# Optimization experiments

Measured on AMD Instinct MI355X. Metric: run time of the kernel, lower is better.

The kernel has to match this reference:

```python
"""Hybrid decoder block: parallel head groups (Hymba-style) of FoX forgetting attention and xLSTM mLSTM,
then a SwiGLU FFN, then a Gemma-3n-style gated per-layer input embedding.

Inputs:  x (BATCH, SEQ, D_MODEL) float32, p (DEPTH, BATCH, SEQ, PLE_DIM) float32, per-layer weights stacked on a leading DEPTH axis.
Output:  (BATCH, SEQ, D_MODEL).
"""
import jax, jax.numpy as jnp
from jax import lax
import numpy as np

D_MODEL = 2048
BATCH = 4
SEQ = 4096
DEPTH = 1

PLE_DIM = 256
ATTN_HEADS = 8
ATTN_HEAD_DIM = 128
ATTN_BLOCK = 128
MLSTM_HEADS = 4
MLSTM_QK_DIM = 128
MLSTM_V_DIM = 256
MLSTM_CHUNK = 64
CONV_WIDTH = 4
ATTN_WIDTH = ATTN_HEADS * ATTN_HEAD_DIM
MLSTM_QK_WIDTH = MLSTM_HEADS * MLSTM_QK_DIM
MLSTM_WIDTH = MLSTM_HEADS * MLSTM_V_DIM
MIX_WIDTH = ATTN_WIDTH + MLSTM_WIDTH
D_FF = -(-8 * D_MODEL // (3 * 256)) * 256
IN_WIDTHS = (ATTN_WIDTH, ATTN_WIDTH, ATTN_WIDTH, ATTN_HEADS,
             MLSTM_QK_WIDTH, MLSTM_QK_WIDTH, MLSTM_WIDTH, MLSTM_HEADS, MLSTM_HEADS, MLSTM_WIDTH)
IN_COLS = sum(IN_WIDTHS)
EPS = 1e-6


def rms_norm(u, w):
    uf = u.astype(jnp.float32)
    y = uf * lax.rsqrt(jnp.mean(uf * uf, axis=-1, keepdims=True) + EPS)
    return y.astype(u.dtype) * w


def causal_dwconv(u, w, b):
    K, C = w.shape
    out = lax.conv_general_dilated(u, w[:, None, :], window_strides=(1,), padding=[(K - 1, 0)],
                                   dimension_numbers=('NWC', 'WIO', 'NWC'), feature_group_count=C)
    return out + b


def forgetting_attention(q, k, v, logf):
    B, S, H, d = q.shape
    q = q.transpose(0, 2, 1, 3)
    k = k.transpose(0, 2, 1, 3)
    v = v.transpose(0, 2, 1, 3)
    c = jnp.cumsum(logf, axis=1).transpose(0, 2, 1)
    kpos = jnp.arange(S)
    scale = d ** -0.5

    def block(bi):
        start = bi * ATTN_BLOCK
        qb = lax.dynamic_slice_in_dim(q, start, ATTN_BLOCK, axis=2)
        cb = lax.dynamic_slice_in_dim(c, start, ATTN_BLOCK, axis=2)
        s = jnp.einsum('bhqd,bhkd->bhqk', qb, k).astype(jnp.float32) * scale
        s = s + cb[..., :, None] - c[..., None, :]
        qpos = start + jnp.arange(ATTN_BLOCK)
        s = jnp.where(kpos[None, :] <= qpos[:, None], s, -jnp.inf)
        pr = jax.nn.softmax(s, axis=-1).astype(v.dtype)
        return jnp.einsum('bhqk,bhkd->bhqd', pr, v)

    o = lax.map(block, jnp.arange(S // ATTN_BLOCK))
    return o.transpose(1, 0, 3, 2, 4).reshape(B, S, H * d)


def mlstm_chunkwise(q, k, v, i_pre, logf):
    B, H, S, dk = q.shape
    dv = v.shape[-1]
    L = MLSTM_CHUNK
    NC = S // L
    qc = jnp.moveaxis(q.reshape(B, H, NC, L, dk), 2, 0)
    kc = jnp.moveaxis(k.reshape(B, H, NC, L, dk), 2, 0)
    vc = jnp.moveaxis(v.reshape(B, H, NC, L, dv), 2, 0)
    ic = jnp.moveaxis(i_pre.reshape(B, H, NC, L), 2, 0)
    fc = jnp.moveaxis(logf.reshape(B, H, NC, L), 2, 0)
    causal = jnp.tril(jnp.ones((L, L), dtype=bool))

    def step(carry, xs):
        C, n, m = carry
        qt, kt, vt, it, ft = xs
        b = jnp.cumsum(ft, axis=-1)
        D = b[..., :, None] - b[..., None, :] + it[..., None, :]
        D = jnp.where(causal, D, -jnp.inf)
        inter = b + m[..., None]
        m_t = jnp.maximum(inter, jnp.max(D, axis=-1))
        w_intra = jnp.exp(D - m_t[..., None])
        w_inter = jnp.exp(inter - m_t)
        s_qk = jnp.einsum('bhtd,bhsd->bhts', qt, kt) * w_intra
        num = jnp.einsum('bhts,bhsv->bhtv', s_qk, vt) + w_inter[..., None] * jnp.einsum('bhvd,bhtd->bhtv', C, qt)
        den = jnp.sum(s_qk, axis=-1) + w_inter * jnp.einsum('bhd,bhtd->bht', n, qt)
        h = num / jnp.maximum(jnp.abs(den), jnp.exp(-m_t))[..., None]
        bL = b[..., -1]
        g = bL[..., None] - b + it
        m_new = jnp.maximum(bL + m, jnp.max(g, axis=-1))
        ws = jnp.exp(g - m_new[..., None])
        wc = jnp.exp(bL + m - m_new)
        C_new = wc[..., None, None] * C + jnp.einsum('bhs,bhsv,bhsd->bhvd', ws, vt, kt)
        n_new = wc[..., None] * n + jnp.einsum('bhs,bhsd->bhd', ws, kt)
        return (C_new, n_new, m_new), h

    init = (jnp.zeros((B, H, dv, dk), jnp.float32), jnp.zeros((B, H, dk), jnp.float32), jnp.zeros((B, H), jnp.float32))
    _, hs = lax.scan(step, init, (qc, kc, vc, ic, fc))
    return jnp.moveaxis(hs, 0, 2).reshape(B, H, S, dv)


def setup_inputs(seed: int = 0) -> dict:
    key = jax.random.key(seed)
    ks = jax.random.split(key, 24)
    f32 = jnp.float32

    def nrm(k, shape, scale):
        return jax.random.normal(k, shape, f32) * scale

    def gain(k, shape):
        return 1.0 + 0.01 * jax.random.normal(k, shape, f32)

    return {
        'x': nrm(ks[0], (BATCH, SEQ, D_MODEL), 1.0),
        'p': nrm(ks[1], (DEPTH, BATCH, SEQ, PLE_DIM), 1.0),
        'w_norm_mix': gain(ks[2], (DEPTH, D_MODEL)),
        'w_in': nrm(ks[3], (DEPTH, D_MODEL, IN_COLS), D_MODEL ** -0.5),
        'fox_f_bias': jnp.linspace(1.0, 5.0, ATTN_HEADS, dtype=f32)[None, :] + nrm(ks[4], (DEPTH, ATTN_HEADS), 0.1),
        'q_norm_w': gain(ks[5], (DEPTH, ATTN_HEAD_DIM)),
        'k_norm_w': gain(ks[6], (DEPTH, ATTN_HEAD_DIM)),
        'mlstm_conv_w': nrm(ks[7], (DEPTH, CONV_WIDTH, 2 * MLSTM_QK_WIDTH), CONV_WIDTH ** -0.5),
        'mlstm_conv_b': nrm(ks[8], (DEPTH, 2 * MLSTM_QK_WIDTH), 0.01),
        'mlstm_i_bias': nrm(ks[9], (DEPTH, MLSTM_HEADS), 0.1),
        'mlstm_f_bias': jnp.linspace(3.0, 6.0, MLSTM_HEADS, dtype=f32)[None, :] + nrm(ks[10], (DEPTH, MLSTM_HEADS), 0.1),
        'mlstm_out_norm_w': gain(ks[11], (DEPTH, MLSTM_WIDTH)),
        'w_out': nrm(ks[12], (DEPTH, MIX_WIDTH, D_MODEL), MIX_WIDTH ** -0.5),
        'w_norm_ffn': gain(ks[13], (DEPTH, D_MODEL)),
        'w_ffn_gate': nrm(ks[14], (DEPTH, D_MODEL, D_FF), D_MODEL ** -0.5),
        'w_ffn_up': nrm(ks[15], (DEPTH, D_MODEL, D_FF), D_MODEL ** -0.5),
        'w_ffn_down': nrm(ks[16], (DEPTH, D_FF, D_MODEL), D_FF ** -0.5),
        'w_norm_ple': gain(ks[17], (DEPTH, D_MODEL)),
        'w_ple_gate': nrm(ks[18], (DEPTH, D_MODEL, D_MODEL), D_MODEL ** -0.5),
        'w_ple_proj': nrm(ks[19], (DEPTH, PLE_DIM, D_MODEL), PLE_DIM ** -0.5),
        'w_ple_post_norm': gain(ks[20], (DEPTH, D_MODEL)),
    }


def reference(x, p, w_norm_mix, w_in, fox_f_bias, q_norm_w, k_norm_w, mlstm_conv_w, mlstm_conv_b,
              mlstm_i_bias, mlstm_f_bias, mlstm_out_norm_w, w_out, w_norm_ffn, w_ffn_gate, w_ffn_up,
              w_ffn_down, w_norm_ple, w_ple_gate, w_ple_proj, w_ple_post_norm):
    B, S, _ = x.shape
    f32 = jnp.float32
    split_points = np.cumsum(IN_WIDTHS)[:-1].tolist()
    for i in range(DEPTH):
        h = rms_norm(x, w_norm_mix[i])
        proj = h @ w_in[i]
        aq, ak, av, af, mq, mk, mv, mi, mf, mo = jnp.split(proj, split_points, axis=-1)

        aq = rms_norm(aq.reshape(B, S, ATTN_HEADS, ATTN_HEAD_DIM), q_norm_w[i])
        ak = rms_norm(ak.reshape(B, S, ATTN_HEADS, ATTN_HEAD_DIM), k_norm_w[i])
        av = av.reshape(B, S, ATTN_HEADS, ATTN_HEAD_DIM)
        a_logf = jax.nn.log_sigmoid(af.astype(f32) + fox_f_bias[i].astype(f32))
        attn_out = forgetting_attention(aq, ak, av, a_logf)

        mqk = jax.nn.silu(causal_dwconv(jnp.concatenate([mq, mk], axis=-1), mlstm_conv_w[i], mlstm_conv_b[i]))
        mq, mk = jnp.split(mqk, 2, axis=-1)
        mq = mq.reshape(B, S, MLSTM_HEADS, MLSTM_QK_DIM).transpose(0, 2, 1, 3).astype(f32) * (MLSTM_QK_DIM ** -0.5)
        mk = mk.reshape(B, S, MLSTM_HEADS, MLSTM_QK_DIM).transpose(0, 2, 1, 3).astype(f32)
        mv = mv.reshape(B, S, MLSTM_HEADS, MLSTM_V_DIM).transpose(0, 2, 1, 3).astype(f32)
        m_i = (mi.astype(f32) + mlstm_i_bias[i].astype(f32)).transpose(0, 2, 1)
        m_logf = jax.nn.log_sigmoid(mf.astype(f32) + mlstm_f_bias[i].astype(f32)).transpose(0, 2, 1)
        ht = mlstm_chunkwise(mq, mk, mv, m_i, m_logf)
        ht = rms_norm(ht.transpose(0, 2, 1, 3), jnp.ones((), f32)).reshape(B, S, MLSTM_WIDTH)
        mlstm_out = (ht.astype(x.dtype) * mlstm_out_norm_w[i]) * jax.nn.sigmoid(mo)

        x = x + jnp.concatenate([attn_out, mlstm_out], axis=-1) @ w_out[i]

        h2 = rms_norm(x, w_norm_ffn[i])
        x = x + (jax.nn.silu(h2 @ w_ffn_gate[i]) * (h2 @ w_ffn_up[i])) @ w_ffn_down[i]

        gate = jax.nn.sigmoid(rms_norm(x, w_norm_ple[i]) @ w_ple_gate[i])
        e = rms_norm(p[i] @ w_ple_proj[i], w_ple_post_norm[i])
        x = x + gate * e
    return x
```

## Files before the change

### kernel.hip

```cpp
#include <hip/hip_runtime.h>
#include <hip/hip_cooperative_groups.h>
#include <hip/hip_bf16.h>
#include <cstdio>
#include <cstdint>
namespace cg = cooperative_groups;

constexpr int NB = 4, SEQ = 4096, DM = 2048, MROWS = NB * SEQ;
constexpr int PLE = 256, AH = 8, MH = 4, DFF = 5632, INC = 6160;
constexpr int PROJ_LD = 6144, NIN = 6400;
constexpr int PC_AQ = 0, PC_AK = 1024, PC_AV = 2048, PC_MQ = 3072, PC_MK = 3584, PC_MV = 4096, PC_MO = 5120;
constexpr float EPS = 1e-6f;
constexpr float LOG2E = 1.4426950408889634f;

typedef unsigned short bf16_t;
typedef float f32x4 __attribute__((ext_vector_type(4)));
typedef float f32x2 __attribute__((ext_vector_type(2)));
typedef unsigned u32x4 __attribute__((ext_vector_type(4)));
typedef unsigned u32x2 __attribute__((ext_vector_type(2)));
typedef __bf16 bf16x2_t __attribute__((ext_vector_type(2)));
__device__ __forceinline__ unsigned cvtpk2(float lo, float hi) { f32x2 v = {lo, hi}; bf16x2_t b = __builtin_convertvector(v, bf16x2_t); return __builtin_bit_cast(unsigned, b); }
__device__ __forceinline__ float bflo(unsigned w) { return __uint_as_float(w << 16); }
__device__ __forceinline__ float bfhi(unsigned w) { return __uint_as_float(w & 0xffff0000u); }
__device__ __forceinline__ float sigmoidf_(float x) { return __builtin_amdgcn_rcpf(1.f + __expf(-x)); }
namespace pg8 {
// ... 412 lines not shown
        else { linScale(p0, p1, __builtin_amdgcn_exp2f(ar - m2row)); linFinish(p0, p1, l_reg, pa0, pa1, pa2, pa3); }               \
        SBAR(); pv_tile<BUF>(o, vb0, pa0, pa1, pa2, pa3); SBAR();                                                                 \
        VMW(); SWRITE_H((BUF) ^ 1);                                                                                               \
        __syncthreads(); } while (0)
    for (int t = 0; t < NT; t += 2) { STEP(t, 0, false); STEP(t + 1, 1, true); }
    { float lv = l_reg; if constexpr (MODE == 1) lv = fmaxf(fabsf(l_reg), cur.aux[AUX_MEXP + qlo + r32]);
      if (hi == 0) li_l[r32] = lv; }
    asm volatile("s_waitcnt lgkmcnt(0)" ::: "memory");
    float rli[16];
#pragma unroll
    for (int r = 0; r < 16; ++r) rli[r] = __builtin_amdgcn_rcpf(li_l[crow(r, hi)]);
    bf16* Ow = cur.O + (size_t)(qlo) * Pitch<MODE>::op;
#pragma unroll
    for (int r = 0; r < 16; ++r) { const int orow = crow(r, hi);
#pragma unroll
        for (int d0 = 0; d0 < 4; ++d0) { const float v = o[d0][r] * rli[r];
            const float vn = __shfl_xor(v, 1);
            if ((r32 & 1) == 0) *(unsigned*)(Ow + (unsigned)(orow * Pitch<MODE>::op + d0 * 32 + r32)) = cvtpk(v, vn); } }
    asm volatile("s_waitcnt lgkmcnt(0)" ::: "memory");
#undef RESC
#undef KBASE
#undef STEP
}
#undef ROWK
#undef ROWV
#undef VMW
#undef VMWN
#undef SLOAD_H
#undef SWRITE_HK
#undef SWRITE_HV
#undef SWRITE_H
#undef SBAR
#undef KSWZ
}
#define LAS __attribute__((address_space(3)))
#define GAS __attribute__((address_space(1)))
#define RLX_AGENT __ATOMIC_RELAXED, __HIP_MEMORY_SCOPE_AGENT
#define XB_TMO      128
#define XB_XCNT(j)  (256  + 64 * (j))
#define XB_XSUB(j)  (1280 + 64 * (j))
#define XB_XGEN(j)  (2304 + 64 * (j))
#define XB_TOP      3328
#define XB_TOPGEN   3392
#define XCD_BAR_WORDS 3456
#define XB_SPIN_CAP (1u << 18)

// ... 50 lines not shown
        } else {
            XB_SPIN(xb_ld(&bar[XB_XGEN(b.x)]) == gen, bar);
            __builtin_amdgcn_fence(__ATOMIC_ACQUIRE, "agent");
            asm volatile("s_waitcnt vmcnt(0)" ::: "memory");
        }
    }
    __syncthreads();
}
constexpr int NWAVES = 8, NTHREADS = NWAVES * 64;
constexpr int LDS_BYTES = 131072 + 4096;
static_assert(fa::LDS_BYTES <= 131072, "attention scratch fits the ring region");
constexpr size_t MiB = 1u << 20;
constexpr size_t WS_SS = 0;
constexpr size_t WS_BAR = 512 * 1024;
constexpr size_t WS_G = 1 * MiB;
constexpr size_t WS_CK = 2 * MiB;
constexpr size_t WS_A2 = 2 * MiB + 512 * 1024, WS_M2 = WS_A2 + 256 * 1024, WS_MEXP = WS_M2 + 256 * 1024, WS_AREF = WS_MEXP + 256 * 1024;
static_assert((WS_MEXP - WS_M2) / 4 == fa::AUX_MEXP && (WS_AREF - WS_M2) / 4 == fa::AUX_AREF, "aux offsets");
constexpr size_t WS_WIN = 4 * MiB, WS_WO = 29 * MiB, WS_WGU = 37 * MiB, WS_WD = 81 * MiB, WS_WPG = 103 * MiB, WS_WPP = 111 * MiB;
constexpr size_t WS_R1 = 112 * MiB;
constexpr size_t WS_R2 = 304 * MiB;
constexpr size_t WS_R3 = 368 * MiB;
constexpr size_t WS_HB = WS_R3, WS_MQ = WS_R3 + 32 * MiB, WS_MK = WS_R3 + 48 * MiB;
constexpr size_t WS_ERAW = 432 * MiB, WS_END = 496 * MiB;

struct Args {
    const float *x, *p, *w_norm_mix, *w_in, *fox_f_bias, *q_norm_w, *k_norm_w, *conv_w, *conv_b, *mi_bias, *mf_bias, *out_norm_w, *w_out, *w_norm_ffn,
                *w_gate, *w_up, *w_down, *w_norm_ple, *w_ple_gate, *w_ple_proj, *w_ple_post;
    float* out; unsigned char* ws;
};

__device__ __forceinline__ float wave_sum(float v) {
#pragma unroll
    for (int o = 1; o < 64; o <<= 1) v += __shfl_xor(v, o);
    return v;
}
__device__ __forceinline__ int win_src_col(int d) {
    if (d < 3072) return d;
    if (d < 5120) return d + 8;
    if (d < 6144) return d + 16;
    if (d < 6152) return 3072 + (d - 6144);
    if (d < 6160) return 5128 + (d - 6152);
    return -1;
}
struct TItem { const float* src4; const float* kw; bf16_t* dst; int ld, K; };
__device__ __forceinline__ TItem p0_item(const Args& A, int it, int lane) {
    constexpr int I_IN = (DM / 64) * (NIN / 32), I_O = (DM / 64) * (DM / 32), I_GU = (DM / 64) * (2 * DFF / 32), I_D = (DFF / 64) * (DM / 32), I_PG = I_O;
// ... 106 lines not shown
    __syncthreads();
    float base = incl - run;
    for (int w = 0; w < wid; ++w) base += red[w];
    if (fox) {
        float* CK = (float*)(A.ws + WS_CK) + (size_t)(b * AH + h) * SEQ + 8 * tid;
#pragma unroll
        for (int i = 0; i < 8; ++i) CK[i] = -(base + lf[i]) * 11.313708498984761f;
    } else {
        const float ib = A.mi_bias[h];
        float a[8], lm[8]; float rm = -__builtin_inff();
#pragma unroll
        for (int i = 0; i < 8; ++i) { a[i] = (Gp[i * 16 + 8 + h] + ib) - (base + lf[i]); rm = fmaxf(rm, a[i]); lm[i] = rm; }
        float im = rm;
#pragma unroll
        for (int o = 1; o < 64; o <<= 1) { const float t = __shfl_up(im, o); if (lane >= o) im = fmaxf(im, t); }
        if (lane == 63) red[8 + wid] = im;
        __syncthreads();
        float ex = __shfl_up(im, 1); if (lane == 0) ex = -__builtin_inff();
        for (int w = 0; w < wid; ++w) ex = fmaxf(ex, red[8 + w]);
        const size_t o0 = (size_t)(b * MH + h) * SEQ + 8 * tid;
        float* A2 = (float*)(A.ws + WS_A2) + o0; float* M2 = (float*)(A.ws + WS_M2) + o0; float* ME = (float*)(A.ws + WS_MEXP) + o0;
#pragma unroll
        for (int i = 0; i < 8; ++i) { const float Mt = fmaxf(0.f, fmaxf(ex, lm[i])); A2[i] = a[i] * LOG2E; M2[i] = Mt * LOG2E; ME[i] = expf(-((base + lf[i]) + Mt)); }
        float tm = rm; tm = fmaxf(tm, __shfl_xor(tm, 1)); tm = fmaxf(tm, __shfl_xor(tm, 2)); tm = fmaxf(tm, __shfl_xor(tm, 4));
        if ((lane & 7) == 0) ((float*)(A.ws + WS_AREF))[(b * MH + h) * SEQ + (tid >> 3)] = tm * LOG2E;
    }
}
__device__ __forceinline__ void unpack8(const u32x4 w, float (&f)[8]) { f[0] = bflo(w.x); f[1] = bfhi(w.x); f[2] = bflo(w.y); f[3] = bfhi(w.y); f[4] = bflo(w.z); f[5] = bfhi(w.z); f[6] = bflo(w.w); f[7] = bfhi(w.w); }
__device__ __forceinline__ u32x4 pack8f(const float (&f)[8]) { u32x4 w; w.x = cvtpk2(f[0], f[1]); w.y = cvtpk2(f[2], f[3]); w.z = cvtpk2(f[4], f[5]); w.w = cvtpk2(f[6], f[7]); return w; }
__device__ __forceinline__ void qk_norm_rows(const Args& A, int gw, int NGW, int lane) {
    bf16_t* PROJ = (bf16_t*)(A.ws + WS_R1);
    const int d0 = (8 * lane) & 127;
    float qw[8], kw[8];
#pragma unroll
    for (int i = 0; i < 8; ++i) { qw[i] = A.q_norm_w[d0 + i]; kw[i] = A.k_norm_w[d0 + i]; }
    for (int m = gw; m < MROWS; m += NGW) {
        bf16_t* p = PROJ + (size_t)m * PROJ_LD + 8 * lane;
        u32x4 raw[4];
#pragma unroll
        for (int j = 0; j < 4; ++j) raw[j] = *(const u32x4*)(p + 512 * j);
#pragma unroll
        for (int j = 0; j < 4; ++j) { float f[8]; unpack8(raw[j], f); float s = 0.f;
#pragma unroll
            for (int i = 0; i < 8; ++i) s += f[i] * f[i];
            s += __shfl_xor(s, 1); s += __shfl_xor(s, 2); s += __shfl_xor(s, 4); s += __shfl_xor(s, 8);
            const float rs = 1.f / sqrtf(s * (1.f / 128.f) + EPS);
#pragma unroll
            for (int i = 0; i < 8; ++i) f[i] = f[i] * rs * (j < 2 ? qw[i] : kw[i]);
// ... 1 lines not shown
    }
}
template <int KPART> __device__ __forceinline__ void mconv_rows(const Args& A, int gw, int NGW, int lane) {
    const bf16_t* PROJ = (const bf16_t*)(A.ws + WS_R1) + (KPART ? PC_MK : PC_MQ) + 8 * lane;
    bf16_t* OUT = (bf16_t*)(A.ws + (KPART ? WS_MK : WS_MQ)) + 8 * lane;
    const int c0 = KPART * 512 + 8 * lane, hh = lane >> 4;
    float w[4][8], bb[8];
#pragma unroll
    for (int j = 0; j < 4; ++j)
#pragma unroll
        for (int i = 0; i < 8; ++i) w[j][i] = A.conv_w[j * 1024 + c0 + i];
#pragma unroll
    for (int i = 0; i < 8; ++i) bb[i] = A.conv_b[c0 + i];
    for (int m = gw; m < MROWS; m += NGW) {
        const int t = m & (SEQ - 1), b = m / SEQ;
        float acc[8];
#pragma unroll
        for (int i = 0; i < 8; ++i) acc[i] = bb[i];
#pragma unroll
        for (int j = 0; j < 4; ++j) { if (t - 3 + j >= 0) { float f[8]; unpack8(*(const u32x4*)(PROJ + (size_t)(m - 3 + j) * PROJ_LD), f);
#pragma unroll
                for (int i = 0; i < 8; ++i) acc[i] = fmaf(w[j][i], f[i], acc[i]); } }
        float sc;
        if (KPART) { const int bh = b * MH + hh; sc = exp2f(((const float*)(A.ws + WS_A2))[(size_t)bh * SEQ + t] - ((const float*)(A.ws + WS_AREF))[bh * SEQ + (t >> 6)]); }
        else sc = 0.08838834764831845f;
#pragma unroll
        for (int i = 0; i < 8; ++i) acc[i] = acc[i] * sigmoidf_(acc[i]) * sc;
        *(u32x4*)(OUT + (size_t)m * 512) = pack8f(acc);
    }
}
__device__ __forceinline__ void mlstm_out_rows(const Args& A, int gw, int NGW, int lane) {
    const bf16_t* HB = (const bf16_t*)(A.ws + WS_HB) + 16 * lane;
    const bf16_t* MO = (const bf16_t*)(A.ws + WS_R1) + PC_MO + 16 * lane;
    bf16_t* MIX = (bf16_t*)(A.ws + WS_R2) + 1024 + 16 * lane;
    float ow[16];
#pragma unroll
    for (int i = 0; i < 16; ++i) ow[i] = A.out_norm_w[16 * lane + i];
    for (int m = gw; m < MROWS; m += NGW) {
        float h[16], g[16];
        { float f[8]; unpack8(*(const u32x4*)(HB + (size_t)m * 1024), f);
#pragma unroll
          for (int i = 0; i < 8; ++i) h[i] = f[i];
          unpack8(*(const u32x4*)(HB + (size_t)m * 1024 + 8), f);
#pragma unroll
          for (int i = 0; i < 8; ++i) h[8 + i] = f[i];
          unpack8(*(const u32x4*)(MO + (size_t)m * PROJ_LD), f);
#pragma unroll
          for (int i = 0; i < 8; ++i) g[i] = f[i];
          unpack8(*(const u32x4*)(MO + (size_t)m * PROJ_LD + 8), f);
#pragma unroll
          for (int i = 0; i < 8; ++i) g[8 + i] = f[i]; }
        float s = 0.f;
#pragma unroll
        for (int i = 0; i < 16; ++i) s += h[i] * h[i];
        s += __shfl_xor(s, 1); s += __shfl_xor(s, 2); s += __shfl_xor(s, 4); s += __shfl_xor(s, 8);
        const float rs = 1.f / sqrtf(s * (1.f / 256.f) + EPS);
        float o[8];
#pragma unroll
        for (int i = 0; i < 8; ++i) o[i] = h[i] * rs * ow[i] * sigmoidf_(g[i]);
        *(u32x4*)(MIX + (size_t)m * DM) = pack8f(o);
#pragma unroll
        for (int i = 0; i < 8; ++i) o[i] = h[8 + i] * rs * ow[8 + i] * sigmoidf_(g[8 + i]);
        *(u32x4*)(MIX + (size_t)m * DM + 8) = pack8f(o);
    }
}
__device__ __forceinline__ fa::BlockRef p3_mblock(const Args& A, int w, int i) {
    const int x = w & 15, g = w >> 4; fa::BlockRef r; const int b = g / MH, h = g % MH; const size_t row0 = (size_t)b * SEQ;
    r.Q = (const fa::bf16*)(A.ws + WS_MQ) + row0 * 512 + h * 128; r.K = (const fa::bf16*)(A.ws + WS_MK) + row0 * 512 + h * 128;
    r.V = (const fa::bf16*)(A.ws + WS_R1) + row0 * PROJ_LD + PC_MV + h * 256 + i * 128; r.O = (fa::bf16*)(A.ws + WS_HB) + row0 * 1024 + h * 256 + i * 128;
    r.aux = (const float*)(A.ws + WS_M2) + (size_t)g * SEQ; r.P0 = x * 256; return r;
}
__device__ __forceinline__ fa::BlockRef p3_fblock(const Args& A, int w, int i) {
    const int x = w & 15, g = w >> 4; fa::BlockRef r; const int bh = 2 * g + i, b = bh / AH, h = bh % AH; const size_t row0 = (size_t)b * SEQ;
    const fa::bf16* PROJ = (const fa::bf16*)(A.ws + WS_R1) + row0 * PROJ_LD + h * 128;
    r.Q = PROJ + PC_AQ; r.K = PROJ + PC_AK; r.V = PROJ + PC_AV; r.O = (fa::bf16*)(A.ws + WS_R2) + row0 * DM + h * 128;
    r.aux = (const float*)(A.ws + WS_CK) + (size_t)bh * SEQ; r.P0 = (15 - x) * 256; return r;
}

#ifndef ONLY
#define ONLY -1
#endif
#ifndef REP0
#define REP0 1
#endif
#ifndef REP1
#define REP1 1
#endif
#ifndef REP3
#define REP3 1
#endif
#ifndef REP6
#define REP6 1
#endif
#ifndef REP2B
#define REP2B 1
#endif
#ifndef REP4
#define REP4 1
#endif
// ... 14 lines not shown
__device__ __forceinline__ Args load_args() {
#if defined(__HIP_DEVICE_COMPILE__)
    const __attribute__((address_space(4))) Args* ap = (const __attribute__((address_space(4))) Args*)__builtin_amdgcn_kernarg_segment_ptr();
    asm volatile("" : "+s"(ap));
    Args a = *ap;
#define FX(f) a.f = as_global(a.f)
    FX(x); FX(p); FX(w_norm_mix); FX(w_in); FX(fox_f_bias); FX(q_norm_w); FX(k_norm_w); FX(conv_w); FX(conv_b); FX(mi_bias); FX(mf_bias); FX(out_norm_w); FX(w_out); FX(w_norm_ffn);
    FX(w_gate); FX(w_up); FX(w_down); FX(w_norm_ple); FX(w_ple_gate); FX(w_ple_proj); FX(w_ple_post); FX(out); FX(ws);
#undef FX
    return a;
#else
    return Args{};
#endif
}
#define ARGS() load_args()
__global__ void __launch_bounds__(NTHREADS, 2) fwd_megakernel(Args Aunused) {
    extern __shared__ __attribute__((aligned(16))) unsigned char lds[];
    cg::grid_group grid = cg::this_grid();
    LAS unsigned char* ldsl = (LAS unsigned char*)lds;
    const int G = gridDim.x, bx = blockIdx.x, NGW = G * NWAVES;
#define LANEVARS() int tid_ = threadIdx.x; asm volatile("" : "+v"(tid_)); const int lane = tid_ & 63, wave = __builtin_amdgcn_readfirstlane(tid_ >> 6), gw = bx * NWAVES + wave; (void)lane; (void)gw

    if (threadIdx.x < 16) ((volatile LAS unsigned*)(ldsl + 131072))[threadIdx.x] = 0u;
    { unsigned* bw = (unsigned*)(ARGS().ws + WS_BAR); if (bx == 0) for (int i = threadIdx.x; i < XCD_BAR_WORDS; i += NTHREADS) bw[i] = 0u; }
    __syncthreads();
    PH(0) for (int rep = 0; rep < REP0; ++rep) { const Args A = ARGS(); LANEVARS(); p0_prologue(A, ldsl, gw, NGW, lane, wave); }
    grid.sync();
    XcdBarrier xbar = xcd_barrier_post((unsigned*)(ARGS().ws + WS_BAR), (volatile LAS unsigned*)(ldsl + 131072));
#define GRID_BAR() xcd_barrier(xbar)
    for (int rep = 0; rep < XSYNC; ++rep) GRID_BAR();
    PH(1) { const Args A = ARGS(); gate_cols(A, ldsl, bx, G); }
    PH(1) for (int rep = 0; rep < REP1; ++rep) { const Args A = ARGS(); unsigned char* ws = A.ws;
        pg8::Gemm g{(const bf16_t*)(ws + WS_R2), (const bf16_t*)(ws + WS_WIN), MROWS, PROJ_LD, DM}; pg8::StaticOrder S; S.init(MROWS, PROJ_LD, G, bx);
        pg8::EpiProj E{(bf16_t*)(ws + WS_R1), (const float*)(ws + WS_SS) + 3 * MROWS};
        pg8::gemm_phase<pg8::EpiProj, pg8::StaticOrder, true, true>(ldsl, g, S, E);
    }
    PH(10) { const Args A = ARGS(); unsigned char* ws = A.ws; float* SS = (float*)(ws + WS_SS);
        pg8::Gemm g{(const bf16_t*)(ws + WS_R3), (const bf16_t*)(ws + WS_WPP), MROWS, DM, PLE}; pg8::StaticOrder S; S.init(MROWS, DM, G, bx);
        pg8::EpiE E{(bf16_t*)(ws + WS_ERAW), SS};
        pg8::gemm_phase<pg8::EpiE, pg8::StaticOrder, true, true>(ldsl, g, S, E);
    }
    GRID_BAR();
    PH(2) for (int rep = 0; rep < REP2A; ++rep) { const Args A = ARGS(); for (int v = bx; v < NB * AH + NB * MH; v += G) { scan_sequence(A, v, (LAS float*)ldsl); __syncthreads(); } }
    PH(2) { const Args A = ARGS(); LANEVARS(); qk_norm_rows(A, gw, NGW, lane); }
    PH(2) for (int rep = 0; rep < REP2A; ++rep) { const Args A = ARGS(); LANEVARS(); mconv_rows<0>(A, gw, NGW, lane); }
    GRID_BAR();
    PH(2) for (int rep = 0; rep < REP2B; ++rep) { const Args A = ARGS(); LANEVARS(); mconv_rows<1>(A, gw, NGW, lane); }
    GRID_BAR();
    PH(3) for (int rep = 0; rep < REP3; ++rep) for (int w = bx; w < 256; w += G) { const Args A = ARGS();
        fa::Seam S;
#ifndef NO_M1
        { fa::BlockRef c = p3_mblock(A, w, 0); fa::attn_prime<1>(c, (char*)lds, S);
#pragma nounroll
          for (int i = 0; i < 2; ++i) { const fa::BlockRef n = p3_mblock(A, w, 1); fa::attn_block<1>(c, n, (char*)lds, S); c = n; } }
        asm volatile("s_waitcnt vmcnt(0)" ::: "memory"); __syncthreads();
#endif
#ifndef NO_M0
        { fa::BlockRef c = p3_fblock(A, w, 0); fa::attn_prime<0>(c, (char*)lds, S);
#pragma nounroll
          for (int i = 0; i < 2; ++i) { const fa::BlockRef n = p3_fblock(A, w, 1); fa::attn_block<0>(c, n, (char*)lds, S); c = n; } }
#endif
        asm volatile("s_waitcnt vmcnt(0)" ::: "memory");
        __syncthreads();
    }
    GRID_BAR();
    PH(4) for (int rep = 0; rep < REP4; ++rep) { const Args A = ARGS(); LANEVARS(); mlstm_out_rows(A, gw, NGW, lane); }
    GRID_BAR();
    PH(5) for (int rep = 0; rep < REP5; ++rep) { const Args A = ARGS(); unsigned char* ws = A.ws; float* SS = (float*)(ws + WS_SS);
        pg8::Gemm g{(const bf16_t*)(ws + WS_R2), (const bf16_t*)(ws + WS_WO), MROWS, DM, DM}; pg8::StaticOrder S; S.init(MROWS, DM, G, bx);
        pg8::EpiRes<false> E{A.x, (bf16_t*)(ws + WS_R3), SS + MROWS, rep == 0};
        pg8::gemm_phase<pg8::EpiRes<false>, pg8::StaticOrder, true, true>(ldsl, g, S, E);
    }
    GRID_BAR();
    PH(6) for (int rep = 0; rep < REP6; ++rep) { const Args A = ARGS(); unsigned char* ws = A.ws; float* SS = (float*)(ws + WS_SS);
        pg8::Gemm g{(const bf16_t*)(ws + WS_R3), (const bf16_t*)(ws + WS_WGU), MROWS, 2 * DFF, DM}; pg8::StaticOrder S; S.init(MROWS, 2 * DFF, G, bx);
        pg8::EpiSwiGLU E{(bf16_t*)(ws + WS_R1), SS + MROWS};
        pg8::gemm_phase<pg8::EpiSwiGLU, pg8::StaticOrder, true, true>(ldsl, g, S, E);
    }
    GRID_BAR();
    PH(7) { const Args A = ARGS(); unsigned char* ws = A.ws; float* SS = (float*)(ws + WS_SS);
        pg8::Gemm g{(const bf16_t*)(ws + WS_R1), (const bf16_t*)(ws + WS_WD), MROWS, DM, DFF}; pg8::StaticOrder S; S.init(MROWS, DM, G, bx);
        pg8::EpiRes<true> E{(const void*)(ws + WS_R3), (bf16_t*)(ws + WS_R2), SS + 2 * MROWS, 1};
        pg8::gemm_phase<pg8::EpiRes<true>, pg8::StaticOrder, true, true>(ldsl, g, S, E);
    }
    GRID_BAR();
    PH(8) { const Args A = ARGS(); unsigned char* ws = A.ws; float* SS = (float*)(ws + WS_SS);
        pg8::Gemm g{(const bf16_t*)(ws + WS_R2), (const bf16_t*)(ws + WS_WPG), MROWS, DM, DM}; pg8::StaticOrder S; S.init(MROWS, DM, G, bx);
        pg8::EpiFinal E{A.out, (const bf16_t*)(ws + WS_R2), (const bf16_t*)(ws + WS_ERAW), A.w_ple_post, SS + 2 * MROWS, SS};
        pg8::gemm_phase<pg8::EpiFinal, pg8::StaticOrder, true, true>(ldsl, g, S, E);
    }
}

extern "C" void kernel_launch(void* const* d_in, const int* in_sizes, int n_in, void* d_out, int out_size, void* d_ws, size_t ws_size, hipStream_t stream) {
    static int grid = 0;
    if (grid == 0) {
        if (n_in != 21 || in_sizes[0] != MROWS * DM || out_size != MROWS * DM || ws_size < WS_END) {
            fprintf(stderr, "kernel_launch: unexpected shapes (n_in %d, in0 %d, out %d, ws %zu; need ws >= %zu)\n", n_in, n_in > 0 ? in_sizes[0] : -1, out_size, ws_size, (size_t)WS_END); grid = -1; return; }
        int dev = 0, cus = 0, per_cu = 0;
        (void)hipGetDevice(&dev); (void)hipDeviceGetAttribute(&cus, hipDeviceAttributeMultiprocessorCount, dev);
        if (hipFuncSetAttribute((const void*)fwd_megakernel, hipFuncAttributeMaxDynamicSharedMemorySize, LDS_BYTES) != hipSuccess) { fprintf(stderr, "kernel_launch: hipFuncSetAttribute failed\n"); grid = -1; return; }
        if (hipOccupancyMaxActiveBlocksPerMultiprocessor(&per_cu, (const void*)fwd_megakernel, NTHREADS, LDS_BYTES) != hipSuccess || per_cu < 1) { fprintf(stderr, "kernel_launch: occupancy query says %d blocks per CU\n", per_cu); per_cu = 1; }
        (void)hipGetLastError();
        if (per_cu > 1) per_cu = 1;
        grid = cus * per_cu;
    }
    if (grid < 0) return;
    Args a{};
    a.x = (const float*)d_in[0]; a.p = (const float*)d_in[1]; a.w_norm_mix = (const float*)d_in[2]; a.w_in = (const float*)d_in[3]; a.fox_f_bias = (const float*)d_in[4];
    a.q_norm_w = (const float*)d_in[5]; a.k_norm_w = (const float*)d_in[6]; a.conv_w = (const float*)d_in[7]; a.conv_b = (const float*)d_in[8]; a.mi_bias = (const float*)d_in[9];
    a.mf_bias = (const float*)d_in[10]; a.out_norm_w = (const float*)d_in[11]; a.w_out = (const float*)d_in[12]; a.w_norm_ffn = (const float*)d_in[13]; a.w_gate = (const float*)d_in[14];
    a.w_up = (const float*)d_in[15]; a.w_down = (const float*)d_in[16]; a.w_norm_ple = (const float*)d_in[17]; a.w_ple_gate = (const float*)d_in[18]; a.w_ple_proj = (const float*)d_in[19];
    a.w_ple_post = (const float*)d_in[20];
    a.out = (float*)d_out; a.ws = (unsigned char*)d_ws;
    void* args[] = {&a};
    hipError_t e = hipLaunchCooperativeKernel((const void*)fwd_megakernel, dim3(grid), dim3(NTHREADS), args, LDS_BYTES, stream);
    if (e != hipSuccess) fprintf(stderr, "kernel_launch: cooperative launch failed: %s (grid %d)\n", hipGetErrorString(e), grid);
}
```

Baseline: 2.129 ms.

## Replace quadratic mLSTM attention with chunkwise state-passing scan across workgroups

Replaces the quadratic parallel mLSTM pass (each block attending over its full causal prefix) with a chunkwise formulation. Each workgroup computes a per-256-row chunk state K^T V plus a normalizer, a group-level scan propagates the decayed states, and each workgroup then combines intra-chunk attention with the carried-in state. Spin-wait group barriers over 16 workgroups coordinate the scan, and the FoX attention block assignment is rebalanced so causal work pairs up evenly. This adds inter-workgroup synchronization and workspace traffic for states, changes the reference-max granularity to 256 rows, and hard-requires a 256-CU grid.

```diff
diff --git a/kernel.hip b/kernel.hip
--- a/kernel.hip
+++ b/kernel.hip
@@ -458,6 +458,122 @@
 #undef KBASE
 #undef STEP
 }
+#define TRRD2(dst, base, off) asm volatile("ds_read_b64_tr_b16 %0, %1 offset:%2" : "=&v"(dst) : "v"(base), "i"(off) : "memory")
+#define FRAG8(l, h) (bf16x8){l[0], l[1], l[2], l[3], h[0], h[1], h[2], h[3]}
+struct StateRef { const bf16* K; const bf16* V; bf16* U; float* nU; float scale; int P0; };
+__device__ __forceinline__ void mlstm_state_block(const StateRef& R, char* lds) {
+    int tid0_ = threadIdx.x; asm volatile("" : "+v"(tid0_));
+    const int tid = tid0_, wid = __builtin_amdgcn_readfirstlane(tid >> 6), lane = tid & 63, r32 = lane & 31, hi = lane >> 5;
+    const int sr = tid >> 4, sc = (tid & 15) * 8, vst0 = v_st(sr, sc), vst1 = v_st(32 + sr, sc);
+    bf16x8 sva0, sva1, svb0, svb1, sk0, sk1;
+#define MS_LOAD(t) do { const bf16* vp_ = R.V + (size_t)(R.P0 + (t) * 64) * 6144; const bf16* kp_ = R.K + (size_t)(R.P0 + (t) * 64) * 512;                 \
+        sva0 = load8(vp_ + (unsigned)(sr * 6144 + sc)); sva1 = load8(vp_ + (unsigned)((32 + sr) * 6144 + sc));                                          \
+        svb0 = load8(vp_ + (unsigned)(sr * 6144 + 128 + sc)); svb1 = load8(vp_ + (unsigned)((32 + sr) * 6144 + 128 + sc));                              \
+        sk0 = load8(kp_ + (unsigned)(sr * 512 + sc)); sk1 = load8(kp_ + (unsigned)((32 + sr) * 512 + sc)); } while (0)
+#define MS_WRITE(b) do { char* B_ = lds + (b) * 49152; *(bf16x8*)(B_ + vst0) = sva0; *(bf16x8*)(B_ + vst1) = sva1; *(bf16x8*)(B_ + 16384 + vst0) = svb0;           \
+        *(bf16x8*)(B_ + 16384 + vst1) = svb1; *(bf16x8*)(B_ + 32768 + vst0) = sk0; *(bf16x8*)(B_ + 32768 + vst1) = sk1; } while (0)
+    f32x16 acc[4] = {}; f32x16 accn = {};
+    const int half = wid >> 2, d0 = wid & 3;
+    const int rb = (int)(uintptr_t)lds + v_rd_base(lane);
+    const int vbw = rb + half * 16384 + d0 * 512, kbw = rb + 32768, knw = kbw + (wid & 3) * 512;
+    const bf16x8 ones = {0x3F80, 0x3F80, 0x3F80, 0x3F80, 0x3F80, 0x3F80, 0x3F80, 0x3F80};
+#define MS_KSTEP(BUF, ks) do { s16x4 bl, bh, al0, ah0, al1, ah1, al2, ah2, al3, ah3, nl, nh;                                                             \
+        TRRD2(bl, vbw, (BUF) * 49152 + (ks) * 4096); TRRD2(bh, vbw, (BUF) * 49152 + (ks) * 4096 + 2048);                                                  \
+        TRRD2(al0, kbw, (BUF) * 49152 + 0 * 512 + (ks) * 4096); TRRD2(ah0, kbw, (BUF) * 49152 + 0 * 512 + (ks) * 4096 + 2048);                            \
+        TRRD2(al1, kbw, (BUF) * 49152 + 1 * 512 + (ks) * 4096); TRRD2(ah1, kbw, (BUF) * 49152 + 1 * 512 + (ks) * 4096 + 2048);                            \
+        TRRD2(al2, kbw, (BUF) * 49152 + 2 * 512 + (ks) * 4096); TRRD2(ah2, kbw, (BUF) * 49152 + 2 * 512 + (ks) * 4096 + 2048);                            \
+        TRRD2(al3, kbw, (BUF) * 49152 + 3 * 512 + (ks) * 4096); TRRD2(ah3, kbw, (BUF) * 49152 + 3 * 512 + (ks) * 4096 + 2048);                            \
+        TRRD2(nl, knw, (BUF) * 49152 + (ks) * 4096); TRRD2(nh, knw, (BUF) * 49152 + (ks) * 4096 + 2048);                                                  \
+        asm volatile("s_waitcnt lgkmcnt(0)" ::: "memory"); SBAR();                                                                                        \
+        const bf16x8 bfr = FRAG8(bl, bh);                                                                                                                 \
+        acc[0] = __builtin_amdgcn_mfma_f32_32x32x16_bf16(FRAG8(al0, ah0), bfr, acc[0], 0, 0, 0);                                                          \
+        acc[1] = __builtin_amdgcn_mfma_f32_32x32x16_bf16(FRAG8(al1, ah1), bfr, acc[1], 0, 0, 0);                                                          \
+        acc[2] = __builtin_amdgcn_mfma_f32_32x32x16_bf16(FRAG8(al2, ah2), bfr, acc[2], 0, 0, 0);                                                          \
+        acc[3] = __builtin_amdgcn_mfma_f32_32x32x16_bf16(FRAG8(al3, ah3), bfr, acc[3], 0, 0, 0);                                                          \
+        accn = __builtin_amdgcn_mfma_f32_32x32x16_bf16(FRAG8(nl, nh), ones, accn, 0, 0, 0); SBAR(); } while (0)
+#define MS_TILE(t, BUF) do { if ((t) + 1 < 4) MS_LOAD((t) + 1); SBAR();                                                                                   \
+        MS_KSTEP(BUF, 0); MS_KSTEP(BUF, 1); MS_KSTEP(BUF, 2); MS_KSTEP(BUF, 3);                                                                            \
+        if ((t) + 1 < 4) { VMW(); MS_WRITE((BUF) ^ 1); } __syncthreads(); } while (0)
+    MS_LOAD(0); VMW(); MS_WRITE(0); __syncthreads();
+    MS_TILE(0, 0); MS_TILE(1, 1); MS_TILE(2, 0); MS_TILE(3, 1);
+#pragma unroll
+    for (int e0 = 0; e0 < 4; ++e0)
+#pragma unroll
+        for (int r = 0; r < 16; ++r) { const float v = acc[e0][r] * R.scale, vn = __shfl_xor(v, 1);
+            if ((r32 & 1) == 0) *(unsigned*)(R.U + (unsigned)((32 * e0 + crow(r, hi)) * 256 + 128 * half + 32 * d0 + r32)) = cvtpk(v, vn); }
+    if (wid < 4 && r32 == 0) {
+#pragma unroll
+        for (int r = 0; r < 16; ++r) R.nU[32 * wid + crow(r, hi)] = accn[r] * R.scale; }
+#undef MS_LOAD
+#undef MS_WRITE
+#undef MS_KSTEP
+#undef MS_TILE
+}
+__device__ __forceinline__ bf16x8 scale8(bf16x8 v, float w) {
+    const u32x4 u = __builtin_bit_cast(u32x4, v); u32x4 r;
+    r.x = cvtpk(::bflo(u.x) * w, ::bfhi(u.x) * w); r.y = cvtpk(::bflo(u.y) * w, ::bfhi(u.y) * w); r.z = cvtpk(::bflo(u.z) * w, ::bfhi(u.z) * w); r.w = cvtpk(::bflo(u.w) * w, ::bfhi(u.w) * w);
+    return __builtin_bit_cast(bf16x8, r);
+}
+struct OutRef { const bf16* Q; const bf16* K; const bf16* V; const bf16* C; const float* nC; bf16* O; const float* aux; float aref, mprev; int P0; };
+__device__ __forceinline__ void mlstm_out_pass(const OutRef& R, char* lds) {
+    int tid0_ = threadIdx.x; asm volatile("" : "+v"(tid0_));
+    const int tid = tid0_, wid = __builtin_amdgcn_readfirstlane(tid >> 6), lane = tid & 63, r32 = lane & 31, hi = lane >> 5;
+    const int qlo = R.P0 + wid * QBLK, qm = qlo + r32 - 4 * hi;
+    char* V_lds = lds; char* K_lds = lds + 2 * SHM_V;
+    float* ws = (float*)(lds + OFF_WS) + wid * 64; float* li_l = ws; const float* ckl = nullptr;
+    const int sr = tid >> 4, sc = (tid & 15) * 8, vst0 = v_st(sr, sc), vst1 = v_st(32 + sr, sc), kws = KSWZ(sr, sc * 2);
+    const int vb0 = (int)(uintptr_t)V_lds + v_rd_base(lane);
+    bf16x8 qr[8], st_v0, st_v1, st_k0, st_k1;
+#pragma unroll
+    for (int d0 = 0; d0 < 8; ++d0) qr[d0] = load8(R.Q + (size_t)qlo * 512 + (unsigned)(r32 * 512 + d0 * 16 + hi * 8));
+    const float m2row = R.aux[qlo + r32];
+    const float fr = __builtin_amdgcn_exp2f(R.aref - m2row), wst = __builtin_amdgcn_exp2f(R.mprev - m2row);
+    float l_reg = 0.f; f32x16 o[4] = {}; f32x16 p0, p1; bf16x8 pa0, pa1, pa2, pa3;
+#define MO_LOADKV(t) do { const bf16* vp_ = R.V + (size_t)(R.P0 + (t) * 64) * 6144; const bf16* kp_ = R.K + (size_t)(R.P0 + (t) * 64) * 512;               \
+        st_v0 = load8(vp_ + (unsigned)(sr * 6144 + sc)); st_v1 = load8(vp_ + (unsigned)((32 + sr) * 6144 + sc));                                        \
+        st_k0 = load8(kp_ + (unsigned)(sr * 512 + sc)); st_k1 = load8(kp_ + (unsigned)((32 + sr) * 512 + sc)); } while (0)
+#define MO_LOADC(j) do { const bf16* cp_ = R.C + (size_t)((j) * 64) * 256; st_v0 = load8(cp_ + (unsigned)(sr * 256 + sc)); st_v1 = load8(cp_ + (unsigned)((32 + sr) * 256 + sc)); } while (0)
+#define MO_WRITEV(b) do { *(bf16x8*)(V_lds + (b) * SHM_V + vst0) = st_v0; *(bf16x8*)(V_lds + (b) * SHM_V + vst1) = st_v1; } while (0)
+#define MO_WRITEK(b) do { *(bf16x8*)(K_lds + (b) * SHM_K + kws) = st_k0; *(bf16x8*)(K_lds + (b) * SHM_K + kws + 32 * 256) = st_k1; } while (0)
+    MO_LOADKV(0); VMW(); MO_WRITEV(0); MO_WRITEK(0); __syncthreads();
+#define MO_STEP(i, BUF) do {                                                                                                                             \
+        if ((i) + 1 < 4) MO_LOADKV((i) + 1); else if ((i) + 1 < 6) MO_LOADC((i) + 1 - 4);                                                                 \
+        SBAR();                                                                                                                                         \
+        if ((i) < 4) { qkt<BUF, 1>(p0, p1, K_lds, ckl, r32, hi, qr); SBAR();                                                                              \
+            { const int kb_ = R.P0 + (i) * 64; if (kb_ + KVBLK - 1 > qlo) mask_tile<1>(p0, p1, qm - kb_); }                                                \
+            linScale(p0, p1, fr); linFinish(p0, p1, l_reg, pa0, pa1, pa2, pa3); }                                                                         \
+        else { pa0 = scale8(qr[4 * ((i) - 4) + 0], wst); pa1 = scale8(qr[4 * ((i) - 4) + 1], wst); pa2 = scale8(qr[4 * ((i) - 4) + 2], wst); pa3 = scale8(qr[4 * ((i) - 4) + 3], wst); } \
+        SBAR(); pv_tile<BUF>(o, vb0, pa0, pa1, pa2, pa3); SBAR();                                                                                        \
+        if ((i) + 1 < 6) { VMW(); MO_WRITEV((BUF) ^ 1); if ((i) + 1 < 4) MO_WRITEK((BUF) ^ 1); }                                                          \
+        __syncthreads(); } while (0)
+    MO_STEP(0, 0); MO_STEP(1, 1); MO_STEP(2, 0); MO_STEP(3, 1); MO_STEP(4, 0); MO_STEP(5, 1);
+    { float qn = 0.f;
+#pragma unroll
+      for (int d0 = 0; d0 < 8; ++d0) { const u32x4 u = __builtin_bit_cast(u32x4, qr[d0]); const f32x4 na = *(const f32x4*)(R.nC + d0 * 16 + hi * 8), nb = *(const f32x4*)(R.nC + d0 * 16 + hi * 8 + 4);
+          qn += ::bflo(u.x) * na[0] + ::bfhi(u.x) * na[1] + ::bflo(u.y) * na[2] + ::bfhi(u.y) * na[3] + ::bflo(u.z) * nb[0] + ::bfhi(u.z) * nb[1] + ::bflo(u.w) * nb[2] + ::bfhi(u.w) * nb[3]; }
+      auto rr = __builtin_amdgcn_permlane32_swap(__float_as_uint(qn), __float_as_uint(qn), false, false);
+      l_reg += wst * (__uint_as_float(rr[0]) + __uint_as_float(rr[1])); }
+    { const float lv = fmaxf(fabsf(l_reg), R.aux[AUX_MEXP + qlo + r32]); if (hi == 0) li_l[r32] = lv; }
+    asm volatile("s_waitcnt lgkmcnt(0)" ::: "memory");
+    float rli[16];
+#pragma unroll
+    for (int r = 0; r < 16; ++r) rli[r] = __builtin_amdgcn_rcpf(li_l[crow(r, hi)]);
+    bf16* Ow = R.O + (size_t)qlo * 1024;
+#pragma unroll
+    for (int r = 0; r < 16; ++r) { const int orow = crow(r, hi);
+#pragma unroll
+        for (int d0 = 0; d0 < 4; ++d0) { const float v = o[d0][r] * rli[r]; const float vn = __shfl_xor(v, 1);
+            if ((r32 & 1) == 0) *(unsigned*)(Ow + (unsigned)(orow * 1024 + d0 * 32 + r32)) = cvtpk(v, vn); } }
+    asm volatile("s_waitcnt lgkmcnt(0)" ::: "memory");
+    __syncthreads();
+#undef MO_LOADKV
+#undef MO_LOADC
+#undef MO_WRITEV
+#undef MO_WRITEK
+#undef MO_STEP
+}
+#undef TRRD2
+#undef FRAG8
 #undef ROWK
 #undef ROWV
 #undef VMW
@@ -554,7 +670,10 @@
 constexpr size_t WS_R2 = 304 * MiB;
 constexpr size_t WS_R3 = 368 * MiB;
 constexpr size_t WS_HB = WS_R3, WS_MQ = WS_R3 + 32 * MiB, WS_MK = WS_R3 + 48 * MiB;
-constexpr size_t WS_ERAW = 432 * MiB, WS_END = 496 * MiB;
+constexpr size_t WS_ERAW = 432 * MiB;
+constexpr size_t WS_UB = 496 * MiB, WS_END = 512 * MiB;
+constexpr size_t WS_CB = WS_WIN, WS_NU = WS_WIN + 16 * MiB, WS_NC = WS_NU + 128 * 1024;
+constexpr size_t WS_GB = WS_BAR + 16384;
 
 struct Args {
     const float *x, *p, *w_norm_mix, *w_in, *fox_f_bias, *q_norm_w, *k_norm_w, *conv_w, *conv_b, *mi_bias, *mf_bias, *out_norm_w, *w_out, *w_norm_ffn,
@@ -707,8 +826,8 @@
         float* A2 = (float*)(A.ws + WS_A2) + o0; float* M2 = (float*)(A.ws + WS_M2) + o0; float* ME = (float*)(A.ws + WS_MEXP) + o0;
 #pragma unroll
         for (int i = 0; i < 8; ++i) { const float Mt = fmaxf(0.f, fmaxf(ex, lm[i])); A2[i] = a[i] * LOG2E; M2[i] = Mt * LOG2E; ME[i] = expf(-((base + lf[i]) + Mt)); }
-        float tm = rm; tm = fmaxf(tm, __shfl_xor(tm, 1)); tm = fmaxf(tm, __shfl_xor(tm, 2)); tm = fmaxf(tm, __shfl_xor(tm, 4));
-        if ((lane & 7) == 0) ((float*)(A.ws + WS_AREF))[(b * MH + h) * SEQ + (tid >> 3)] = tm * LOG2E;
+        float tm = rm; tm = fmaxf(tm, __shfl_xor(tm, 1)); tm = fmaxf(tm, __shfl_xor(tm, 2)); tm = fmaxf(tm, __shfl_xor(tm, 4)); tm = fmaxf(tm, __shfl_xor(tm, 8)); tm = fmaxf(tm, __shfl_xor(tm, 16));
+        if ((lane & 31) == 0) ((float*)(A.ws + WS_AREF))[(b * MH + h) * SEQ + (tid >> 5)] = tm * LOG2E;
     }
 }
 __device__ __forceinline__ void unpack8(const u32x4 w, float (&f)[8]) { f[0] = bflo(w.x); f[1] = bfhi(w.x); f[2] = bflo(w.y); f[3] = bfhi(w.y); f[4] = bflo(w.z); f[5] = bfhi(w.z); f[6] = bflo(w.w); f[7] = bfhi(w.w); }
@@ -756,7 +875,7 @@
 #pragma unroll
                 for (int i = 0; i < 8; ++i) acc[i] = fmaf(w[j][i], f[i], acc[i]); } }
         float sc;
-        if (KPART) { const int bh = b * MH + hh; sc = exp2f(((const float*)(A.ws + WS_A2))[(size_t)bh * SEQ + t] - ((const float*)(A.ws + WS_AREF))[bh * SEQ + (t >> 6)]); }
+        if (KPART) { const int bh = b * MH + hh; sc = exp2f(((const float*)(A.ws + WS_A2))[(size_t)bh * SEQ + t] - ((const float*)(A.ws + WS_AREF))[bh * SEQ + (t >> 8)]); }
         else sc = 0.08838834764831845f;
 #pragma unroll
         for (int i = 0; i < 8; ++i) acc[i] = acc[i] * sigmoidf_(acc[i]) * sc;
@@ -798,17 +917,45 @@
         *(u32x4*)(MIX + (size_t)m * DM + 8) = pack8f(o);
     }
 }
-__device__ __forceinline__ fa::BlockRef p3_mblock(const Args& A, int w, int i) {
-    const int x = w & 15, g = w >> 4; fa::BlockRef r; const int b = g / MH, h = g % MH; const size_t row0 = (size_t)b * SEQ;
-    r.Q = (const fa::bf16*)(A.ws + WS_MQ) + row0 * 512 + h * 128; r.K = (const fa::bf16*)(A.ws + WS_MK) + row0 * 512 + h * 128;
-    r.V = (const fa::bf16*)(A.ws + WS_R1) + row0 * PROJ_LD + PC_MV + h * 256 + i * 128; r.O = (fa::bf16*)(A.ws + WS_HB) + row0 * 1024 + h * 256 + i * 128;
-    r.aux = (const float*)(A.ws + WS_M2) + (size_t)g * SEQ; r.P0 = x * 256; return r;
+__device__ __forceinline__ void group_barrier(unsigned* cnt, unsigned target) {
+    asm volatile("s_waitcnt vmcnt(0)" ::: "memory");
+    __syncthreads();
+    if (threadIdx.x == 0) {
+        __builtin_amdgcn_fence(__ATOMIC_RELEASE, "agent");
+        asm volatile("s_waitcnt vmcnt(0)" ::: "memory");
+        (void)__hip_atomic_fetch_add(cnt, 1u, RLX_AGENT);
+        unsigned sp = 0;
+        while (__hip_atomic_load(cnt, RLX_AGENT) < target) { __builtin_amdgcn_s_sleep(1); if (++sp > (1u << 22)) break; }
+        __builtin_amdgcn_fence(__ATOMIC_ACQUIRE, "agent");
+        asm volatile("s_waitcnt vmcnt(0)" ::: "memory");
+    }
+    __syncthreads();
+}
+__device__ __forceinline__ void mlstm_scan(const Args& A, int g, int x) {
+    int tid_ = threadIdx.x; asm volatile("" : "+v"(tid_));
+    const float* M2 = (const float*)(A.ws + WS_M2) + (size_t)g * SEQ;
+    const bf16_t* U = (const bf16_t*)(A.ws + WS_UB) + (size_t)g * 16 * 32768 + 2048 * x + 4 * tid_;
+    bf16_t* C = (bf16_t*)(A.ws + WS_CB) + (size_t)g * 16 * 32768 + 2048 * x + 4 * tid_;
+    u32x2 uu[15];
+#pragma unroll
+    for (int b = 0; b < 15; ++b) uu[b] = *(const u32x2*)(U + (size_t)b * 32768);
+    f32x4 c = {0.f, 0.f, 0.f, 0.f}; *(u32x2*)C = (u32x2){0u, 0u};
+    float mp = 0.f;
+#pragma unroll
+    for (int b = 0; b < 15; ++b) { const float me = M2[256 * b + 255]; const float gdec = (b == 0) ? 0.f : __builtin_amdgcn_exp2f(mp - me); mp = me;
+        c = c * gdec + (f32x4){bflo(uu[b].x), bfhi(uu[b].x), bflo(uu[b].y), bfhi(uu[b].y)};
+        u32x2 w; w.x = cvtpk2(c[0], c[1]); w.y = cvtpk2(c[2], c[3]); *(u32x2*)(C + (size_t)(b + 1) * 32768) = w; }
+    if (x == 0 && tid_ < 128) {
+        const float* nU = (const float*)(A.ws + WS_NU) + (size_t)g * 16 * 128 + tid_; float* nC = (float*)(A.ws + WS_NC) + (size_t)g * 16 * 128 + tid_;
+        float n = 0.f; nC[0] = 0.f; float mq = 0.f;
+        for (int b = 0; b < 15; ++b) { const float me = M2[256 * b + 255]; const float gdec = (b == 0) ? 0.f : __builtin_amdgcn_exp2f(mq - me); mq = me; n = n * gdec + nU[b * 128]; nC[(b + 1) * 128] = n; }
+    }
 }
 __device__ __forceinline__ fa::BlockRef p3_fblock(const Args& A, int w, int i) {
-    const int x = w & 15, g = w >> 4; fa::BlockRef r; const int bh = 2 * g + i, b = bh / AH, h = bh % AH; const size_t row0 = (size_t)b * SEQ;
+    const int x = w & 15, g = w >> 4; fa::BlockRef r; const int bh = 2 * g + (x >> 3), b = bh / AH, h = bh % AH; const size_t row0 = (size_t)b * SEQ;
     const fa::bf16* PROJ = (const fa::bf16*)(A.ws + WS_R1) + row0 * PROJ_LD + h * 128;
     r.Q = PROJ + PC_AQ; r.K = PROJ + PC_AK; r.V = PROJ + PC_AV; r.O = (fa::bf16*)(A.ws + WS_R2) + row0 * DM + h * 128;
-    r.aux = (const float*)(A.ws + WS_CK) + (size_t)bh * SEQ; r.P0 = (15 - x) * 256; return r;
+    r.aux = (const float*)(A.ws + WS_CK) + (size_t)bh * SEQ; r.P0 = (i == 0 ? (x & 7) : 15 - (x & 7)) * 256; return r;
 }
 
 #ifndef ONLY
@@ -869,7 +1016,7 @@
 #define LANEVARS() int tid_ = threadIdx.x; asm volatile("" : "+v"(tid_)); const int lane = tid_ & 63, wave = __builtin_amdgcn_readfirstlane(tid_ >> 6), gw = bx * NWAVES + wave; (void)lane; (void)gw
 
     if (threadIdx.x < 16) ((volatile LAS unsigned*)(ldsl + 131072))[threadIdx.x] = 0u;
-    { unsigned* bw = (unsigned*)(ARGS().ws + WS_BAR); if (bx == 0) for (int i = threadIdx.x; i < XCD_BAR_WORDS; i += NTHREADS) bw[i] = 0u; }
+    { unsigned* bw = (unsigned*)(ARGS().ws + WS_BAR); if (bx == 0) for (int i = threadIdx.x; i < 4096 + 16 * 64; i += NTHREADS) bw[i] = 0u; }
     __syncthreads();
     PH(0) for (int rep = 0; rep < REP0; ++rep) { const Args A = ARGS(); LANEVARS(); p0_prologue(A, ldsl, gw, NGW, lane, wave); }
     grid.sync();
@@ -894,19 +1041,26 @@
     GRID_BAR();
     PH(2) for (int rep = 0; rep < REP2B; ++rep) { const Args A = ARGS(); LANEVARS(); mconv_rows<1>(A, gw, NGW, lane); }
     GRID_BAR();
-    PH(3) for (int rep = 0; rep < REP3; ++rep) for (int w = bx; w < 256; w += G) { const Args A = ARGS();
+    PH(3) for (int rep = 0; rep < REP3; ++rep) { const Args A = ARGS(); const int w = bx & 255, x = w & 15, g = w >> 4;
+        unsigned char* ws = A.ws; unsigned* gcnt = (unsigned*)(ws + WS_GB) + 64 * g;
+        const int b = g / MH, h = g % MH; const size_t row0 = (size_t)b * SEQ;
+        const float* M2 = (const float*)(ws + WS_M2) + (size_t)g * SEQ; const float aref = ((const float*)(ws + WS_AREF))[g * SEQ + x];
+        const fa::bf16* MQp = (const fa::bf16*)(ws + WS_MQ) + row0 * 512 + h * 128; const fa::bf16* MKp = (const fa::bf16*)(ws + WS_MK) + row0 * 512 + h * 128;
+        const fa::bf16* MVp = (const fa::bf16*)(ws + WS_R1) + row0 * PROJ_LD + PC_MV + h * 256;
+        { fa::StateRef R{MKp, MVp, (fa::bf16*)(ws + WS_UB) + (size_t)(g * 16 + x) * 32768, (float*)(ws + WS_NU) + (g * 16 + x) * 128, exp2f(aref - M2[256 * x + 255]), 256 * x};
+          fa::mlstm_state_block(R, (char*)lds); }
+        group_barrier(gcnt, 16u * (2 * rep + 1));
+        mlstm_scan(A, g, x);
+        group_barrier(gcnt, 16u * (2 * rep + 2));
+#pragma nounroll
+        for (int half = 0; half < 2; ++half) {
+            fa::OutRef R{MQp, MKp, MVp + half * 128, (const fa::bf16*)(ws + WS_CB) + (size_t)(g * 16 + x) * 32768 + half * 128, (const float*)(ws + WS_NC) + (g * 16 + x) * 128,
+                         (fa::bf16*)(ws + WS_HB) + row0 * 1024 + h * 256 + half * 128, M2, aref, x > 0 ? M2[256 * x - 1] : 0.f, 256 * x};
+            fa::mlstm_out_pass(R, (char*)lds); }
         fa::Seam S;
-#ifndef NO_M1
-        { fa::BlockRef c = p3_mblock(A, w, 0); fa::attn_prime<1>(c, (char*)lds, S);
-#pragma nounroll
-          for (int i = 0; i < 2; ++i) { const fa::BlockRef n = p3_mblock(A, w, 1); fa::attn_block<1>(c, n, (char*)lds, S); c = n; } }
-        asm volatile("s_waitcnt vmcnt(0)" ::: "memory"); __syncthreads();
-#endif
-#ifndef NO_M0
         { fa::BlockRef c = p3_fblock(A, w, 0); fa::attn_prime<0>(c, (char*)lds, S);
 #pragma nounroll
           for (int i = 0; i < 2; ++i) { const fa::BlockRef n = p3_fblock(A, w, 1); fa::attn_block<0>(c, n, (char*)lds, S); c = n; } }
-#endif
         asm volatile("s_waitcnt vmcnt(0)" ::: "memory");
         __syncthreads();
     }
@@ -950,6 +1104,7 @@
         (void)hipGetLastError();
         if (per_cu > 1) per_cu = 1;
         grid = cus * per_cu;
+        if (grid != 256) { fprintf(stderr, "kernel_launch: this kernel is laid out for a 256-CU device (got %d workgroups)\n", grid); grid = -1; return; }
     }
     if (grid < 0) return;
     Args a{};
```

After: 2.023 ms. -5.0%, faster.
